# Optimization experiments

Measured on AMD Instinct MI355X. Metric: run time of the kernel, lower is better.

The kernel has to match this reference:

```python
import math
import jax
import jax.numpy as jnp
from jax import lax

D_MODEL = 1024
BATCH = 16
SEQ = 256
DEPTH = 4
DEC_BATCH = 2
DEC_SEQ = 1024
PAST_LEN = 256

F32 = jnp.float32
GRID_W = 64
N_ADA = 9
D_FF = 2816
GROUP_W = D_MODEL // 4
MIX_W = 4 * GROUP_W
CHUNK = 64
Q_BLOCK = 128
RMS_EPS = 1e-6

HG_HEADS = 4
HG_DK = GROUP_W // HG_HEADS
HG_DV = GROUP_W // HG_HEADS
HY_W = GROUP_W
HY_EMB = 33
HY_BANDS = (HY_EMB - 1) // 2
HY_FH = 64
HY_TARGET = 1e-2
HY_FAST = 0.3
HY_SLOW = 1.5
MLA_HEADS = 4
MLA_NOPE = 64
MLA_ROPE = 32
MLA_V = GROUP_W // MLA_HEADS
MLA_Q_LORA = 256
MLA_KV_LORA = 128
ROPE_BASE = 10000.0
GD_HEADS = 4
GD_DK = 64
GD_DV = GROUP_W // GD_HEADS

HG_COLS = 5 * GROUP_W
HY_COLS = 3 * HY_W
MLA_COLS = MLA_Q_LORA + MLA_KV_LORA + MLA_ROPE
GD_COLS = 4 * GROUP_W + 4 * GD_HEADS
IN_COLS = HG_COLS + HY_COLS + MLA_COLS + GD_COLS


def rms_norm(x, g):
    xf = x.astype(F32)
    y = xf * lax.rsqrt(jnp.mean(xf * xf, axis=-1, keepdims=True) + RMS_EPS)
    return (y * g.astype(F32)).astype(x.dtype)


def l2_norm(x):
    return x * lax.rsqrt(jnp.sum(x * x, axis=-1, keepdims=True) + 1e-6)


def heads(x, n):
    B, T, _ = x.shape
    return x.reshape(B, T, n, -1).transpose(0, 2, 1, 3)


def merge_heads(x):
    B, n, T, d = x.shape
    return x.transpose(0, 2, 1, 3).reshape(B, T, n * d)


def head_norm_gate(o, g_norm, gate):
    o = rms_norm(o.transpose(0, 2, 1, 3), g_norm)
    B, T, H, d = o.shape
    return o.reshape(B, T, H * d) * jax.nn.silu(gate)


def conv3_centred(x, w):
    xp = jnp.pad(x, ((0, 0), (1, 1), (0, 0)))
    return xp[:, :-2] * w[0] + xp[:, 1:-1] * w[1] + xp[:, 2:] * w[2]


def swiglu(h, w_gu, w_down):
    gate, up = jnp.split(h @ w_gu, 2, axis=-1)
    return (jax.nn.silu(gate) * up) @ w_down


def adaln(cond, w, b):
    return (jax.nn.silu(cond) @ w + b).reshape(cond.shape[0], N_ADA, D_MODEL)


def rope_tables(rows):
    T = rows * GRID_W
    row = jnp.repeat(jnp.arange(rows, dtype=F32), GRID_W)
    col = (jnp.arange(T) % GRID_W).astype(F32)
    pairs = MLA_ROPE // 4
    inv = ROPE_BASE ** (-jnp.arange(pairs, dtype=F32) / pairs)
    ang = jnp.concatenate([row[:, None] * inv, col[:, None] * inv], axis=-1)
    return jnp.cos(ang), jnp.sin(ang)


def apply_rope(x, cos, sin):
    xn, xr = x[..., :MLA_NOPE], x[..., MLA_NOPE:]
    x1, x2 = jnp.split(xr, 2, axis=-1)
    return jnp.concatenate([xn, x1 * cos - x2 * sin, x2 * cos + x1 * sin], axis=-1)


def attention(q, k, v, scale):
    B, H, T, dq = q.shape
    nb = T // Q_BLOCK
    qb = q.reshape(B, H, nb, Q_BLOCK, dq).transpose(2, 0, 1, 3, 4)

    def block(qi):
        s = jnp.einsum('bhqd,bhkd->bhqk', qi, k).astype(F32) * scale
        p = jax.nn.softmax(s, axis=-1)
        return jnp.einsum('bhqk,bhkd->bhqd', p.astype(v.dtype), v)

    o = lax.map(block, qb)
    return o.transpose(1, 2, 0, 3, 4).reshape(B, H, T, -1)


def hgrn2_chunk_scan(q, k, v, log_f, s0):
    B, H, T, dk = q.shape
    n = T // CHUNK
    q, k, v, log_f = (a.reshape(B, H, n, CHUNK, a.shape[-1]) for a in (q, k, v, log_f))
    b = jnp.cumsum(log_f, axis=3)
    causal = jnp.tril(jnp.ones((CHUNK, CHUNK), bool))
    rel = jnp.where(causal[:, :, None], b[:, :, :, :, None, :] - b[:, :, :, None, :, :], -jnp.inf)
    scores = jnp.einsum('bhnik,bhnjk,bhnijk->bhnij', q, k, jnp.exp(rel))
    o_intra = jnp.einsum('bhnij,bhnjv->bhniv', scores, v)
    q_in = q * jnp.exp(b)
    k_out = k * jnp.exp(b[:, :, :, -1:] - b)
    decay = jnp.exp(b[:, :, :, -1])

    def step(s, xs):
        qi, ki, vi, di = xs
        o = jnp.einsum('bhck,bhkv->bhcv', qi, s)
        s = s * di[..., None] + jnp.einsum('bhck,bhcv->bhkv', ki, vi)
        return s, o

    xs = tuple(jnp.moveaxis(a, 2, 0) for a in (q_in, k_out, v, decay))
    s_fin, o_inter = lax.scan(step, s0, xs)
    o = o_intra + jnp.moveaxis(o_inter, 0, 2)
    return o.reshape(B, H, T, -1), s_fin


def hgrn2_mixer(u, lb, g_norm, s0):
    q, i, g, z_f, z_b = jnp.split(u, 5, axis=-1)
    q = heads(q, HG_HEADS) * HG_DK ** -0.5
    v = heads(i, HG_HEADS)
    out = 0.0
    finals = []
    for d, z in enumerate((z_f, z_b)):
        log_f = heads(jnp.logaddexp(jnp.log(lb[d]), jnp.log1p(-lb[d]) + jax.nn.log_sigmoid(z)), HG_HEADS)
        k = -jnp.expm1(log_f)
        if d == 0:
            o, s = hgrn2_chunk_scan(q, k, v, log_f, s0[:, d])
        else:
            o, s = hgrn2_chunk_scan(jnp.flip(q, 2), jnp.flip(k, 2), jnp.flip(v, 2), jnp.flip(log_f, 2), s0[:, d])
            o = jnp.flip(o, 2)
        out = out + o
        finals.append(s)
    return head_norm_gate(out, g_norm.reshape(HG_HEADS, HG_DV), g), jnp.stack(finals, axis=1)


def hyena_filter(L, w1, b1, freq, w2, b2, w3):
    w1, b1, freq, w2, b2, w3 = (a.astype(F32) for a in (w1, b1, freq, w2, b2, w3))
    pos = jnp.arange(L, dtype=F32)
    t = pos / (L - 1)
    bands = jnp.linspace(1e-4, HY_BANDS - 1, HY_BANDS, dtype=F32)
    ang = (2.0 * math.pi / L) * pos[:, None] * bands[None, :]
    z = jnp.concatenate([t[:, None], jnp.cos(ang), -jnp.sin(ang)], axis=-1)
    h = jnp.sin(freq * (z @ w1 + b1))
    h = jnp.sin(freq * (h @ w2 + b2))
    h = h @ w3
    max_decay = math.log(HY_TARGET) / HY_FAST
    min_decay = math.log(HY_TARGET) / HY_SLOW
    deltas = jnp.linspace(min_decay, max_decay, HY_W, dtype=F32)
    window = jnp.exp(-t[:, None] * jnp.abs(deltas)[None, :])
    h_f, h_b = h[:, :HY_W] * window, h[:, HY_W:] * window
    return jnp.concatenate([h_f, jnp.zeros((1, HY_W), F32), jnp.flip(h_b[1:], axis=0)], axis=0)


def hyena_mixer(u, conv_w, conv_b, w1, b1, freq, w2, b2, w3, skip):
    B, T, _ = u.shape
    uc = conv3_centred(u, conv_w) + conv_b
    x0, x1, v = jnp.split(uc, 3, axis=-1)
    z = x1 * v
    filt = hyena_filter(T, w1, b1, freq, w2, b2, w3)
    y = jnp.fft.irfft(jnp.fft.rfft(z, n=2 * T, axis=1) * jnp.fft.rfft(filt, n=2 * T, axis=0)[None], n=2 * T, axis=1)[:, :T]
    return x0 * (y + z * skip)


def mla_keys_values(ckv, krope, w_kv_up):
    B, S, _ = ckv.shape
    kv = heads(ckv @ w_kv_up, MLA_HEADS)
    k_nope, v = kv[..., :MLA_NOPE], kv[..., MLA_NOPE:]
    k = jnp.concatenate([k_nope, jnp.broadcast_to(krope[:, None], (B, MLA_HEADS, S, MLA_ROPE))], axis=-1)
    return k, v


def mla_mixer(u, q_norm_a, w_q_up, kv_norm_a, w_kv_up, qk_norm, rope, ctx):
    cq, ckv, krope = jnp.split(u, [MLA_Q_LORA, MLA_Q_LORA + MLA_KV_LORA], axis=-1)
    q = heads(rms_norm(cq, q_norm_a) @ w_q_up, MLA_HEADS)
    ckv = rms_norm(ckv, kv_norm_a)
    k, v = mla_keys_values(ckv, krope, w_kv_up)
    q = rms_norm(q, qk_norm[0])
    k = rms_norm(k, qk_norm[1])
    if ctx is not None:
        q = apply_rope(q, rope[0], rope[1])
        k = apply_rope(k, rope[0], rope[1])
        kc, vc = mla_keys_values(ctx[0], ctx[1], w_kv_up)
        k = jnp.concatenate([k, rms_norm(kc, qk_norm[1])], axis=2)
        v = jnp.concatenate([v, vc], axis=2)
    o = attention(q, k, v, (MLA_NOPE + MLA_ROPE) ** -0.5)
    return merge_heads(o), ckv, krope


def gdn_chunk_scan(q, k, v, beta, log_a, s0):
    B, H, T, dk = q.shape
    n = T // CHUNK
    q, k, v = (a.reshape(B, H, n, CHUNK, a.shape[-1]) for a in (q, k, v))
    beta, log_a = (a.reshape(B, H, n, CHUNK) for a in (beta, log_a))
    G = jnp.cumsum(log_a, axis=-1)
    incl = jnp.tril(jnp.ones((CHUNK, CHUNK), bool))
    strict = jnp.tril(jnp.ones((CHUNK, CHUNK), F32), -1)
    decay = jnp.exp(jnp.where(incl, G[..., :, None] - G[..., None, :], -jnp.inf))
    kb = k * beta[..., None]
    lmat = jnp.einsum('bhnik,bhnjk->bhnij', kb, k) * decay * strict
    eye = jnp.eye(CHUNK, dtype=F32)
    tmat = lax.linalg.triangular_solve(eye + lmat, jnp.broadcast_to(eye, lmat.shape), left_side=True, lower=True, unit_diagonal=True)
    u_w = tmat @ (v * beta[..., None])
    w_w = tmat @ (kb * jnp.exp(G)[..., None])
    attn = jnp.einsum('bhnik,bhnjk->bhnij', q, k) * decay
    q_in = q * jnp.exp(G)[..., None]
    k_out = k * jnp.exp(G[..., -1:] - G)[..., None]
    a_last = jnp.exp(G[..., -1])

    def step(s, xs):
        qi, ki, wi, ui, ai, di = xs
        v_new = ui - wi @ s
        o = qi @ s + ai @ v_new
        s = s * di[..., None, None] + jnp.swapaxes(ki, -1, -2) @ v_new
        return s, o

    xs = tuple(jnp.moveaxis(a, 2, 0) for a in (q_in, k_out, w_w, u_w, attn, a_last))
    s_fin, o = lax.scan(step, s0, xs)
    return jnp.moveaxis(o, 0, 2).reshape(B, H, T, -1), s_fin


def gdn_mixer(u, conv_w, a_log, dt_bias, g_norm, s0):
    B, T, _ = u.shape
    qkv, g, ab = jnp.split(u, [3 * GROUP_W, 4 * GROUP_W], axis=-1)
    qkv = jax.nn.silu(conv3_centred(qkv, conv_w))
# ... rest of the reference not shown
```

## Files before the change

kernel.hip:

```cpp
#define REP_SCANC 2
#include <hip/hip_runtime.h>
#include <hip/hip_cooperative_groups.h>
#include <stdint.h>
#include <math.h>
#include <cstdio>
#include <type_traits>
namespace cg = cooperative_groups;

namespace pg8 {
#define PG8_LAS __attribute__((address_space(3)))
typedef unsigned short bf16_t;
typedef short bf16x8 __attribute__((ext_vector_type(8)));
typedef float f32x4 __attribute__((ext_vector_type(4)));
typedef unsigned u32x4 __attribute__((ext_vector_type(4)));
constexpr int BM = 256, BK = 64, HALF = 128, HTB = HALF * BK * 2  , STAGE_BYTES = 8 * HTB, NXCD = 8, WGM = 8;

__host__ __device__ __forceinline__ int lds_byte(int r, int c) { const int st = (r >> 4) * 2 + (c >> 5), rr = r & 15, cc = c & 31, ob = rr * 64 + cc * 2; return st * 1024 + (ob ^ (((ob >> 9) & 1) << 5)); }
__host__ __device__ __forceinline__ void stage_rc(int b, int& R, int& C) { const int st = b / 1024, sb = b % 1024, swz = sb ^ (((sb >> 9) & 1) << 5); R = (st >> 1) * 16 + swz / 64; C = (st & 1) * 32 + (swz % 64) / 2; }
__host__ __device__ __forceinline__ int perm32(int rho) { const int n = rho >> 4, i = rho & 15; return 8 * (i >> 2) + 4 * n + (i & 3); }

struct Unit { int pm, pn; };
struct Gemm { const bf16_t* A; const bf16_t* Bt; int M, N, K; };

struct StaticOrder {
// ... 228 lines not shown
                        v[4 * n + i] = g * __builtin_amdgcn_rcpf(1.f + __expf(-g)) * up; }
                u32x4 w; w.x = pg8::cvt_pk_bf16(v[0], v[1]); w.y = pg8::cvt_pk_bf16(v[2], v[3]); w.z = pg8::cvt_pk_bf16(v[4], v[5]); w.w = pg8::cvt_pk_bf16(v[6], v[7]);
                *(u32x4*)rowp = w;
            }
    }
};
struct EpiF32 {
    static constexpr bool PERM = false, AFTER_DRAIN = false;
    float* C; int ldc;
    __device__ __forceinline__ void operator()(const f32x4 (&acc)[2][2][4][2], const pg8::Unit& u, int wr, int wc, int fr, int fq) const {
        const int row0 = u.pm * 256 + wr * 64 + fr, col0 = u.pn * 256 + wc * 32 + 4 * fq;
#pragma unroll
        for (int ai = 0; ai < 2; ++ai)
#pragma unroll
            for (int m = 0; m < 4; ++m) { float* rowp = C + (size_t)(row0 + ai * 128 + m * 16) * ldc + col0;
#pragma unroll
                for (int bj = 0; bj < 2; ++bj)
#pragma unroll
                    for (int n = 0; n < 2; ++n) *(f32x4*)(rowp + bj * 128 + n * 16) = acc[ai][bj][m][n]; }
    }
};
struct EpiResid {
    static constexpr bool PERM = false, AFTER_DRAIN = false;
    float* X; const float* gate; float coef;
    __device__ __forceinline__ void operator()(const f32x4 (&acc)[2][2][4][2], const pg8::Unit& u, int wr, int wc, int fr, int fq) const {
        const int row0 = u.pm * 256 + wr * 64 + fr, col0 = u.pn * 256 + wc * 32 + 4 * fq;
        const float* g = gate + (size_t)panel_ci(u.pm) * NADA * D + col0;
        f32x4 gv[2][2];
#pragma unroll
        for (int bj = 0; bj < 2; ++bj)
#pragma unroll
            for (int n = 0; n < 2; ++n) gv[bj][n] = *(const f32x4*)(g + bj * 128 + n * 16) * coef;
#pragma unroll
        for (int ai = 0; ai < 2; ++ai)
#pragma unroll
            for (int m = 0; m < 4; ++m) { float* rowp = X + (size_t)(row0 + ai * 128 + m * 16) * D + col0;
#pragma unroll
                for (int bj = 0; bj < 2; ++bj)
#pragma unroll
                    for (int n = 0; n < 2; ++n) { f32x4* q = (f32x4*)(rowp + bj * 128 + n * 16); *q = *q + gv[bj][n] * acc[ai][bj][m][n]; } }
    }
};

__device__ __forceinline__ void ph_init(KP p) {
    const int tix = otid();
    const int n4 = M * D / 4, np4 = M_P * D / 4;
    for (int i = blockIdx.x * NTHREADS + tix; i < n4; i += gridDim.x * NTHREADS) {
        const float4 v = (i < np4) ? ((const float4*)p->x_prompt)[i] : ((const float4*)p->x_sample)[i - np4];
        ((float4*)p->X)[i] = v;
    }
}

__device__ __forceinline__ void ph_ada(KP p, LAS float* sc  ) {
    const int tix = otid();
    const int lane = tix & 63, wv = tix >> 6;
    for (int i = tix; i < 3 * 1024; i += NTHREADS) {
        const int ci = i >> 10, k = i & 1023;
        const float v = (ci == 0) ? p->c_ctx[k] : p->c[(ci - 1) * 1024 + k];
        sc[i] = siluf_(v);
    }
    __syncthreads();
    LAS float* part = sc + 3 * 1024;
    const int NJ = NADA * D, NG = DEPTH * (NJ / 64);
    const int trips = (NG + gridDim.x - 1) / gridDim.x;
    for (int it = 0; it < trips; ++it) {
        const int item = it * gridDim.x + blockIdx.x; const bool act = item < NG;
        const int l = act ? item / (NJ / 64) : 0, j = (act ? item % (NJ / 64) : 0) * 64 + lane;
        float a0 = 0.f, a1 = 0.f, a2 = 0.f;
        if (act) {
            const float* w = p->w_ada + (size_t)l * D * NJ + (size_t)(wv * 128) * NJ + j;
#pragma unroll 16
            for (int k = 0; k < 128; ++k) { const float wvv = w[(size_t)k * NJ]; const int kk = wv * 128 + k; a0 += sc[kk] * wvv; a1 += sc[1024 + kk] * wvv; a2 += sc[2048 + kk] * wvv; }
        }
// ... 231 lines not shown
    } else {
        const int h = part - 4;
        bf16x8 akv[4];
        if (!isctx) {
            const float* u = p->U + (size_t)(tok0 + tq) * INCP + MLA_OFF;
            float x[4][8]; float ss = 0.f;
#pragma unroll
            for (int s = 0; s < 4; ++s) { const f32x4 a = *(const f32x4*)(u + 256 + 32 * s + 8 * g), c = *(const f32x4*)(u + 256 + 32 * s + 8 * g + 4);
#pragma unroll
                for (int j = 0; j < 4; ++j) { x[s][j] = a[j]; x[s][4 + j] = c[j]; ss += a[j] * a[j] + c[j] * c[j]; } }
            ss = red_g(ss, lane);
            const float rstd = 1.0f / sqrtf(ss * (1.0f / 128.f) + RMS_EPS);
            float* oc = p->o_ckv + ((size_t)(b * DEPTH + l) * T_P + t0 + tq) * 128;
#pragma unroll
            for (int s = 0; s < 4; ++s) { const float* gn = p->kv_norm_a + l * 128 + 32 * s + 8 * g; float v[8];
#pragma unroll
                for (int j = 0; j < 8; ++j) v[j] = x[s][j] * rstd * gn[j];
                akv[s] = pack8(v);
                if (!sample && h == 0) { *(f32x4*)(oc + 32 * s + 8 * g) = (f32x4){v[0], v[1], v[2], v[3]}; *(f32x4*)(oc + 32 * s + 8 * g + 4) = (f32x4){v[4], v[5], v[6], v[7]}; } }
        } else {
            const float* cp = p->cache_ckv + ((size_t)(b * DEPTH + l) * PAST + t0 + tq) * 128;
#pragma unroll
            for (int s = 0; s < 4; ++s) { const f32x4 a = *(const f32x4*)(cp + 32 * s + 8 * g), c = *(const f32x4*)(cp + 32 * s + 8 * g + 4);
                const float v[8] = {a[0], a[1], a[2], a[3], c[0], c[1], c[2], c[3]}; akv[s] = pack8(v); }
        }
        float kr[2][4];
#pragma unroll
        for (int i = 0; i < 4; ++i)
#pragma unroll
            for (int tt = 0; tt < 2; ++tt) {
                const int tk = 4 * g + i;
                kr[tt][i] = isctx ? p->cache_krope[((size_t)(b * DEPTH + l) * PAST + t0 + tk) * 32 + 16 * tt + tq]
                                  : p->U[(size_t)(tok0 + tk) * INCP + MLA_OFF + 384 + 16 * tt + tq];
                if (!isctx && !sample && h == 0) p->o_krope[((size_t)(b * DEPTH + l) * T_P + t0 + tk) * 32 + 16 * tt + tq] = kr[tt][i];
            }
        const float* qn1 = p->qk_norm + (size_t)(l * 2 + 1) * 96;
        const bf16* Wkv = p->WKVT + (size_t)l * 512 * 128;
        const bool smp = isctx || sample;
        const int nk = smp ? NKS : T_P, key0 = (isctx ? T_S + t0 : t0) + 4 * g;
        bf16* Kbase = smp ? p->KBS + (size_t)(b * 4) * NKS * 96 : p->KBP + (size_t)(b * 4) * T_P * 96;
        bf16* Vbase = smp ? p->VTS + (size_t)(b * 4) * 64 * NKS : p->VTP + (size_t)(b * 4) * 64 * T_P;
        f32x4 c[8];
#pragma unroll
        for (int tile = 0; tile < 8; ++tile) { c[tile] = (f32x4){0.f, 0.f, 0.f, 0.f};
            const bf16* wr = Wkv + (size_t)(h * 128 + 16 * tile + tq) * 128 + 8 * g;
#pragma unroll
            for (int s = 0; s < 4; ++s) c[tile] = __builtin_amdgcn_mfma_f32_16x16x32_bf16(akv[s], *(const bf16x8*)(wr + 32 * s), c[tile], 0, 0, 0); }
#pragma unroll
        for (int i = 0; i < 4; ++i) {
            float ss = kr[0][i] * kr[0][i] + kr[1][i] * kr[1][i];
#pragma unroll
            for (int tile = 0; tile < 4; ++tile) ss += c[tile][i] * c[tile][i];
            ss = red16(ss, lane);
            const float rstd = 1.0f / sqrtf(ss * (1.0f / 96.f) + RMS_EPS);
            float v[6];
#pragma unroll
            for (int tile = 0; tile < 4; ++tile) v[tile] = c[tile][i] * rstd * qn1[16 * tile + tq];
            v[4] = kr[0][i] * rstd * qn1[64 + tq]; v[5] = kr[1][i] * rstd * qn1[80 + tq];
            if (rope) { const float x1 = v[4], x2 = v[5]; v[4] = x1 * cs[i] - x2 * sn[i]; v[5] = x2 * cs[i] + x1 * sn[i]; }
            bf16* ko = Kbase + ((size_t)h * nk + key0 + i) * 96 + tq;
#pragma unroll
            for (int tile = 0; tile < 6; ++tile) ko[16 * tile] = (bf16)f2bf(v[tile]);
        }
#pragma unroll
        for (int tile = 4; tile < 8; ++tile) {
            u32x2 w; w.x = pk2(c[tile][0], c[tile][1]); w.y = pk2(c[tile][2], c[tile][3]);
            *(u32x2*)(Vbase + ((size_t)h * 64 + 16 * (tile - 4) + tq) * nk + key0) = w;
        }
// ... 5 lines not shown
    const int r0 = run * 16;
    int ci, T, row0, t0, b; row_info(r0, ci, T, row0, t0, b);
    const bool first = (t0 == 0), last = (t0 + 16 == T);
    if (kind == 0) {
        const float* u = p->U + (size_t)r0 * INCP + GD_OFF + cg * 64 + lane;
        const float* cw = p->gdn_conv_w + (size_t)l * 3 * 768 + cg * 64 + lane;
        float uq[18], uk[18];
#pragma unroll
        for (int i = 0; i < 18; ++i) { const bool ok = !((i == 0 && first) || (i == 17 && last));
            uq[i] = ok ? u[(ptrdiff_t)(i - 1) * INCP] : 0.f; uk[i] = ok ? u[(ptrdiff_t)(i - 1) * INCP + 256] : 0.f; }
        const float q0 = cw[0], q1 = cw[768], q2 = cw[1536], k0 = cw[256], k1 = cw[768 + 256], k2 = cw[1536 + 256];
#pragma unroll
        for (int i = 0; i < 16; ++i) {
            const float vq = siluf_(q0 * uq[i] + q1 * uq[i + 1] + q2 * uq[i + 2]);
            const float vk = siluf_(k0 * uk[i] + k1 * uk[i + 1] + k2 * uk[i + 2]);
            const float sq = wave_sum(vq * vq, lane), sk = wave_sum(vk * vk, lane);
            p->GQ[(size_t)(r0 + i) * 256 + cg * 64 + lane] = vq * (1.0f / sqrtf(sq + 1e-6f)) * 0.125f;
            const float qn_ = vq * (1.0f / sqrtf(sq + 1e-6f)) * 0.125f, kn_ = vk * (1.0f / sqrtf(sk + 1e-6f));
            p->GK[(size_t)(r0 + i) * 256 + cg * 64 + lane] = kn_;
            p->GQB[(size_t)(r0 + i) * 256 + cg * 64 + lane] = (bf16)f2bf(qn_);
            p->GKB[(size_t)(r0 + i) * 256 + cg * 64 + lane] = (bf16)f2bf(kn_);
        }
    } else if (kind == 1) {
        const float* u = p->U + (size_t)r0 * INCP + GD_OFF + 512 + cg * 64 + lane;
        const float* cw = p->gdn_conv_w + (size_t)l * 3 * 768 + 512 + cg * 64 + lane;
        float uv[18];
#pragma unroll
        for (int i = 0; i < 18; ++i) { const bool ok = !((i == 0 && first) || (i == 17 && last)); uv[i] = ok ? u[(ptrdiff_t)(i - 1) * INCP] : 0.f; }
        const float w0 = cw[0], w1 = cw[768], w2 = cw[1536];
#pragma unroll
        for (int i = 0; i < 16; ++i) p->GV[(size_t)(r0 + i) * 256 + cg * 64 + lane] = siluf_(w0 * uv[i] + w1 * uv[i + 1] + w2 * uv[i + 2]);
        if (cg == 0 && lane < 8) {
            const float dtb = p->gdn_dt_bias[l * 8 + lane], na = -expf(p->gdn_a_log[l * 8 + lane]);
#pragma unroll
            for (int i = 0; i < 16; ++i) {
                const float* ua = p->U + (size_t)(r0 + i) * INCP + GD_OFF + 1024 + lane;
                const float x = ua[0] + dtb, bb = ua[8];
                const float sp = (x > 20.f) ? x : log1pf(expf(x));
                p->GA[(size_t)(r0 + i) * 8 + lane] = expf(na * sp);
                p->GLA[(size_t)(r0 + i) * 8 + lane] = na * sp;
                p->GBT[(size_t)(r0 + i) * 8 + lane] = sigmoidf_(bb);
            }
        }
    } else if (kind == 2) {
        const int c = cg * 64 + lane;
        const float* u = p->U + (size_t)r0 * INCP + HY_OFF + c;
        const float* cw = p->hy_conv_w + (size_t)l * 3 * 768 + c;
        const float* cb = p->hy_conv_b + (size_t)l * 768 + c;
        float u0[18], u1[18], u2[18];
#pragma unroll
        for (int i = 0; i < 18; ++i) { const bool ok = !((i == 0 && first) || (i == 17 && last));
            u0[i] = ok ? u[(ptrdiff_t)(i - 1) * INCP] : 0.f; u1[i] = ok ? u[(ptrdiff_t)(i - 1) * INCP + 256] : 0.f; u2[i] = ok ? u[(ptrdiff_t)(i - 1) * INCP + 512] : 0.f; }
        const float a0 = cw[0], a1 = cw[768], a2 = cw[1536], b0 = cw[256], b1 = cw[768 + 256], b2 = cw[1536 + 256], c0 = cw[512], c1 = cw[768 + 512], c2 = cw[1536 + 512];
        const float ba = cb[0], bb = cb[256], bc = cb[512];
#pragma unroll
        for (int i = 0; i < 16; ++i) {
            const float x0 = a0 * u0[i] + a1 * u0[i + 1] + a2 * u0[i + 2] + ba;
            const float x1 = b0 * u1[i] + b1 * u1[i + 1] + b2 * u1[i + 2] + bb;
            const float vv = c0 * u2[i] + c1 * u2[i + 1] + c2 * u2[i + 2] + bc;
            p->X0[(size_t)(r0 + i) * 256 + c] = x0;
            p->Z[(size_t)(r0 + i) * 256 + c] = x1 * vv;
        }
    } else {
        const int c = cg * 64 + lane;
        const float* u = p->U + (size_t)r0 * INCP + HG_OFF + c;
        const float lb0 = p->LB[(l * 2 + 0) * 256 + c], lb1 = p->LB[(l * 2 + 1) * 256 + c];
#pragma unroll
        for (int i = 0; i < 16; ++i) {
            const float q = u[(size_t)i * INCP], zf = u[(size_t)i * INCP + 768], zb = u[(size_t)i * INCP + 1024];
            p->HQ[(size_t)(r0 + i) * 256 + c] = q * 0.125f;
            p->HF[(size_t)(r0 + i) * 256 + c] = lb0 + (1.f - lb0) * sigmoidf_(zf);
            p->HF[((size_t)M + r0 + i) * 256 + c] = lb1 + (1.f - lb1) * sigmoidf_(zb);
        }
    }
}
__device__ __forceinline__ void ph_prep(KP p, int l) {
    const int tix = otid();
    const int lane = tix & 63, wv = tix >> 6;
    const int gw = wv * gridDim.x + blockIdx.x, NW = gridDim.x * 8;
    for (int it = gw; it < 3200 + 6144; it += NW) {
        if (it < 3072) mla_wave(p, l, it >> 3, it & 7, lane);
        else if (it < 3200) { const int j = it - 3072; mla_wave(p, l, 384 + (j >> 2), 4 + (j & 3), lane); }
        else { const int j = it - 3200; tok_wave(p, l, j >> 4, (j >> 2) & 3, j & 3, lane); }
    }
}

constexpr int NCS = 96, NITEM = NCS * 8;
constexpr int HCH = 32, NHCS = 192, NHITEM = NHCS * 8;
struct ChunkInfo { int seq, c, nch, T, row0; bool prompt; };
__device__ __forceinline__ ChunkInfo chunk_info(int cs) {
    ChunkInfo ci;
    if (cs < 64) { ci.seq = cs >> 2; ci.c = cs & 3; ci.nch = 4; ci.T = T_P; ci.row0 = ci.seq * T_P; ci.prompt = true; }
    else { const int j = cs - 64; ci.seq = 16 + (j >> 4); ci.c = j & 15; ci.nch = 16; ci.T = T_S; ci.row0 = M_P + (j >> 4) * T_S; ci.prompt = false; }
    return ci;
}
__device__ __forceinline__ int first_cs(int seq) { return seq < 16 ? seq * 4 : 64 + (seq - 16) * 16; }
__device__ __forceinline__ ChunkInfo hchunk_info(int cs) {
    ChunkInfo ci;
    if (cs < 128) { ci.seq = cs >> 3; ci.c = cs & 7; ci.nch = 8; ci.T = T_P; ci.row0 = ci.seq * T_P; ci.prompt = true; }
    else { const int j = cs - 128; ci.seq = 16 + (j >> 5); ci.c = j & 31; ci.nch = 32; ci.T = T_S; ci.row0 = M_P + (j >> 5) * T_S; ci.prompt = false; }
    return ci;
}
__device__ __forceinline__ int first_hcs(int seq) { return seq < 16 ? seq * 8 : 128 + (seq - 16) * 32; }

__device__ __forceinline__ void hgrn_passA(KP p, int item, int lane) {
// ... 17 lines not shown
    p->HD[(size_t)item * 64 + lane] = suf;
    f32x4* so = (f32x4*)(p->HS + (size_t)item * 4096 + lane * 64);
#pragma unroll
    for (int v = 0; v < 16; ++v) so[v] = (f32x4){S[4 * v], S[4 * v + 1], S[4 * v + 2], S[4 * v + 3]};
}
__device__ __forceinline__ void gdn_passA(KP p, int item, int half, int lane) {
    const int cs = item >> 3, dir = (item >> 2) & 1, h = item & 3;
    const ChunkInfo ci = chunk_info(cs);
    float S[64];
#pragma unroll
    for (int k = 0; k < 64; ++k) S[k] = (half && k == lane) ? 1.f : 0.f;
    for (int s = 0; s < 64; ++s) {
        const int g = ci.c * 64 + s, t = dir ? ci.T - 1 - g : g;
        const size_t r = (size_t)(ci.row0 + t);
        const float kv = p->GK[r * 256 + h * 64 + lane];
        const float vi = half ? 0.f : p->GV[r * 256 + h * 64 + lane];
        const float a = p->GA[r * 8 + dir * 4 + h], beta = p->GBT[r * 8 + dir * 4 + h];
        float kS = 0.f;
#pragma unroll
        for (int k = 0; k < 64; ++k) kS += bcast(kv, k) * S[k];
        const float cc = beta * (vi - a * kS);
#pragma unroll
        for (int k = 0; k < 64; ++k) S[k] = a * S[k] + bcast(kv, k) * cc;
    }
    float* so = (half ? p->GP : p->GS) + (size_t)item * 4096 + lane;
#pragma unroll
    for (int k = 0; k < 64; ++k) so[k * 64] = S[k];
}
template <int K0, int N, class F> __device__ __forceinline__ void sfor(F&& f) { if constexpr (K0 < N) { f(std::integral_constant<int, K0>{}); sfor<K0 + 1, N>(f); } }
__device__ __forceinline__ float perm_f(float v, int srclane) { return __builtin_bit_cast(float, __builtin_amdgcn_ds_bpermute(srclane << 2, __builtin_bit_cast(int, v))); }
__device__ __forceinline__ float rdl(float v, int k) { return __builtin_bit_cast(float, __builtin_amdgcn_readlane(__builtin_bit_cast(int, v), k)); }
__device__ __forceinline__ int gdn_row(const ChunkInfo& ci, int dir, int i) { const int g = ci.c * 64 + i; return ci.row0 + (dir ? ci.T - 1 - g : g); }

__device__ __forceinline__ void gdnL_wave(KP p, int item, int lane, LAS float* lm  ) {
    asm volatile("" : "+v"(lane));
    const int cs = item >> 3, dir = (item >> 2) & 1, h = item & 3;
    const ChunkInfo ci = chunk_info(cs);
    const int tq = lane & 15, g = lane >> 4;
    const int rl = gdn_row(ci, dir, lane);
    float G = p->GLA[(size_t)rl * 8 + dir * 4 + h];
    const float beta = p->GBT[(size_t)rl * 8 + dir * 4 + h];
#pragma unroll
    for (int o = 1; o < 64; o <<= 1) { const float t = perm_f(G, lane >= o ? lane - o : lane); if (lane >= o) G += t; }
    const float Glast = rdl(G, 63);
    const float eG = __expf(G);
    {
        bf16x8 kf[4][2], qf[4][2];
#pragma unroll
        for (int tt = 0; tt < 4; ++tt) { const size_t r = (size_t)gdn_row(ci, dir, 16 * tt + tq);
#pragma unroll
            for (int s = 0; s < 2; ++s) { kf[tt][s] = *(const bf16x8*)(p->GKB + r * 256 + h * 64 + 32 * s + 8 * g); qf[tt][s] = *(const bf16x8*)(p->GQB + r * 256 + h * 64 + 32 * s + 8 * g); } }
        bf16* att = p->ATT + (size_t)item * 4096;
#pragma unroll
        for (int rt = 0; rt < 4; ++rt)
#pragma unroll
            for (int ct = 0; ct <= rt; ++ct) {
                f32x4 kk = (f32x4){0.f, 0.f, 0.f, 0.f}, qk = (f32x4){0.f, 0.f, 0.f, 0.f};
#pragma unroll
                for (int s = 0; s < 2; ++s) { kk = __builtin_amdgcn_mfma_f32_16x16x32_bf16(kf[rt][s], kf[ct][s], kk, 0, 0, 0); qk = __builtin_amdgcn_mfma_f32_16x16x32_bf16(qf[rt][s], kf[ct][s], qk, 0, 0, 0); }
                const int j = 16 * ct + tq; const float Gj = perm_f(G, j);
#pragma unroll
                for (int r = 0; r < 4; ++r) { const int i = 16 * rt + 4 * g + r;
                    const float Gi = perm_f(G, i), bi = perm_f(beta, i);
                    const float dec = (j <= i) ? __expf(Gi - Gj) : 0.f;
                    lm[i * 64 + j] = (j < i) ? bi * kk[r] * dec : 0.f;
                    att[i * 64 + j] = (bf16)f2bf(qk[r] * dec); }
            }
    }
    asm volatile("s_waitcnt lgkmcnt(0)" ::: "memory");
#pragma unroll 1
    for (int which = 0; which < 2; ++which) {
        float X[64];
        const float* src = (which ? p->GK : p->GV) + h * 64 + lane;
        const float sc = which ? eG : 1.0f;
        const float bsc = beta * sc;
        sfor<0, 64>([&](auto ic) { constexpr int I = decltype(ic)::value; X[I] = rdl(bsc, I) * src[(size_t)gdn_row(ci, dir, I) * 256]; });
        sfor<1, 64>([&](auto ic) { constexpr int I = decltype(ic)::value;
            float a = X[I];
            sfor<0, (I + 3) / 4>([&](auto mc) { constexpr int M4 = decltype(mc)::value;
                const f32x4 l4 = *(const LAS f32x4*)(lm + I * 64 + 4 * M4);
                if constexpr (4 * M4 + 0 < I) a -= l4[0] * X[4 * M4 + 0];
                if constexpr (4 * M4 + 1 < I) a -= l4[1] * X[4 * M4 + 1];
                if constexpr (4 * M4 + 2 < I) a -= l4[2] * X[4 * M4 + 2];
                if constexpr (4 * M4 + 3 < I) a -= l4[3] * X[4 * M4 + 3]; });
            X[I] = a; });
        if (which == 0) { float* ub = p->UB + (size_t)item * 4096 + lane;
            sfor<0, 64>([&](auto ic) { constexpr int I = decltype(ic)::value; ub[I * 64] = X[I]; }); }
        else { bf16* wn = p->WN + (size_t)item * 4096 + lane;
            sfor<0, 64>([&](auto ic) { constexpr int I = decltype(ic)::value; wn[I * 64] = (bf16)f2bf(-X[I]); }); }
    }
    {
        bf16* qg = p->QG + (size_t)item * 4096 + lane;
        LAS bf16* kt = (LAS bf16*)lm;
        const float eo = __expf(Glast - G);
#pragma unroll 1
        for (int ib = 0; ib < 64; ib += 16) {
            float gq[16], gk[16];
#pragma unroll
            for (int i = 0; i < 16; ++i) { const size_t r = (size_t)gdn_row(ci, dir, ib + i); gq[i] = p->GQ[r * 256 + h * 64 + lane]; gk[i] = p->GK[r * 256 + h * 64 + lane]; }
#pragma unroll
            for (int i = 0; i < 16; ++i) { qg[(ib + i) * 64] = (bf16)f2bf(gq[i] * rdl(eG, ib + i)); kt[lane * 64 + ib + i] = (bf16)f2bf(gk[i] * rdl(eo, ib + i)); }
        }
        asm volatile("s_waitcnt lgkmcnt(0)" ::: "memory");
        u32x4* ko = (u32x4*)(p->KOT + (size_t)item * 4096);
#pragma unroll
        for (int it = 0; it < 8; ++it) ko[it * 64 + lane] = ((const LAS u32x4*)lm)[it * 64 + lane];
        if (lane == 0) p->EGL[item] = __expf(Glast);
        asm volatile("s_waitcnt lgkmcnt(0)" ::: "memory");
    }
}

__device__ __forceinline__ bf16x8 frag2(const bf16* p0) {
    const bf16x4 a = *(const bf16x4*)p0, b = *(const bf16x4*)(p0 + 16);
    bf16x8 f; f[0] = a[0]; f[1] = a[1]; f[2] = a[2]; f[3] = a[3]; f[4] = b[0]; f[5] = b[1]; f[6] = b[2]; f[7] = b[3]; return f;
}
__device__ __forceinline__ bf16x8 packC(const f32x4& t0, const f32x4& t1) { const float v[8] = {t0[0], t0[1], t0[2], t0[3], t1[0], t1[1], t1[2], t1[3]}; return pack8(v); }

struct GdnS1 { bf16x8 w[8]; f32x4 u[4]; };
__device__ __forceinline__ bf16x8 frag2o(const bf16* base  , int off) {
    const bf16x4 a = *(const bf16x4*)(base + off), b = *(const bf16x4*)(base + off + 16);
    bf16x8 f; f[0] = a[0]; f[1] = a[1]; f[2] = a[2]; f[3] = a[3]; f[4] = b[0]; f[5] = b[1]; f[6] = b[2]; f[7] = b[3]; return f;
}
__device__ __forceinline__ void gdnS_load1(GdnS1& o, KP p, size_t item, int lo, int uo) {
    const bf16* Wn = p->WN + item * 4096;
    const float* Ub = p->UB + item * 4096;
#pragma unroll
    for (int jt = 0; jt < 4; ++jt) { o.w[2 * jt] = frag2o(Wn, lo + (16 * jt) * 64); o.w[2 * jt + 1] = frag2o(Wn, lo + (16 * jt) * 64 + 32);
#pragma unroll
        for (int r = 0; r < 4; ++r) o.u[jt][r] = Ub[uo + (16 * jt + r) * 64]; }
}
__device__ __forceinline__ void gdnS_wave(KP p, int l, int sdh, int ct, int lane) {
    asm volatile("" : "+v"(lane));
    const int tq = lane & 15, g = lane >> 4;
    const int lo = tq * 64 + 4 * g, uo = (4 * g) * 64 + 16 * ct + tq;
    const int seq = sdh >> 3, dir = (sdh >> 2) & 1, h = sdh & 3;
    const bool prompt = seq < 16; const int nch = prompt ? 4 : 16, cs0 = first_cs(seq);
    f32x4 s[4];
    {
        const float* s0 = p->state_gdn + ((size_t)(((prompt ? 0 : seq - 16) * DEPTH + l) * 2 + dir) * 4 + h) * 4096 + 16 * ct + tq;
#pragma unroll
// ... 39 lines not shown
        o[2] = __builtin_amdgcn_mfma_f32_16x16x32_bf16(af[2], bV0, o[2], 0, 0, 0);
        o[2] = __builtin_amdgcn_mfma_f32_16x16x32_bf16(af[3], bV1, o[2], 0, 0, 0);
        o[3] = __builtin_amdgcn_mfma_f32_16x16x32_bf16(af[4], bV0, o[3], 0, 0, 0);
        o[3] = __builtin_amdgcn_mfma_f32_16x16x32_bf16(af[5], bV1, o[3], 0, 0, 0);
        if (c + 1 < nch || prompt) {
#pragma unroll
            for (int dt = 0; dt < 4; ++dt) {
                f32x4 a = s[dt] * egl;
                a = __builtin_amdgcn_mfma_f32_16x16x32_bf16(kf[2 * dt], bV0, a, 0, 0, 0);
                a = __builtin_amdgcn_mfma_f32_16x16x32_bf16(kf[2 * dt + 1], bV1, a, 0, 0, 0);
                s[dt] = a;
            }
        }
#pragma unroll
        for (int it = 0; it < 4; ++it)
#pragma unroll
            for (int r = 0; r < 4; ++r) { const size_t row = (size_t)gdn_row(ci, dir, 16 * it + 4 * g + r);
                p->OG[((size_t)dir * M + row) * 256 + h * 64 + 16 * ct + tq] = o[it][r]; }
    }
    if (prompt) {
        float* so = p->o_sgd + ((size_t)((seq * DEPTH + l) * 2 + dir) * 4 + h) * 4096 + 16 * ct + tq;
#pragma unroll
        for (int rt = 0; rt < 4; ++rt)
#pragma unroll
            for (int r = 0; r < 4; ++r) so[(16 * rt + 4 * g + r) * 64] = s[rt][r];
    }
}

__device__ __forceinline__ void ph_scanA(KP p, LAS unsigned char* lds) {
    const int tix = otid();
    const int lane = tix & 63, wv = tix >> 6;
    LAS float* lm = (LAS float*)(lds + wv * 16384);
    const int gw = wv * gridDim.x + blockIdx.x;
    const int NW = gridDim.x * 8, NIT = NITEM + NHITEM;
#pragma unroll 1
    for (int rnd = 0, it = gw; it < NIT; ++rnd) {
        if (it < NITEM) gdnL_wave(p, it, lane, lm);
        else hgrn_passA(p, it - NITEM, lane);
        it = (rnd == 0) ? NW + (NW - 1 - gw) : it + NW;
    }
}

template <int NCH>
__device__ __forceinline__ float hgrn_passB_elem(KP p, int cs0, int dir, int h, int k, int kvx, float s) {
    float loc[NCH], dd[NCH];
#pragma unroll
    for (int c = 0; c < NCH; ++c) { const size_t item = (size_t)((cs0 + c) * 2 + dir) * 4 + h; loc[c] = p->HS[item * 4096 + kvx]; dd[c] = p->HD[item * 64 + k]; }
#pragma unroll
    for (int c = 0; c < NCH; ++c) { const size_t item = (size_t)((cs0 + c) * 2 + dir) * 4 + h; p->HS2[item * 4096 + kvx] = s; s = dd[c] * s + loc[c]; }
    return s;
}
__device__ __forceinline__ void hgrn_passB(KP p, int l, int gt, int gn) {
    for (int e = gt; e < 18 * 8 * 4096; e += gn) {
        const int sdh = e >> 12, kvx = e & 4095, k = kvx >> 6;
        const int seq = sdh >> 3, dir = (sdh >> 2) & 1, h = sdh & 3;
        if (seq < 16) {
            const float s = hgrn_passB_elem<8>(p, first_hcs(seq), dir, h, k, kvx, 0.f);
            p->o_shg[((size_t)((seq * DEPTH + l) * 2 + dir) * 4 + h) * 4096 + kvx] = s;
        } else {
            const float s0 = p->state_hgrn[((size_t)(((seq - 16) * DEPTH + l) * 2 + dir) * 4 + h) * 4096 + kvx];
            (void)hgrn_passB_elem<32>(p, first_hcs(seq), dir, h, k, kvx, s0);
        }
    }
}
__device__ __forceinline__ void split8(const float (&x)[8], bf16x8& hi, bf16x8& lo) {
    float h[8], r[8];
#pragma unroll
    for (int j = 0; j < 8; ++j) { h[j] = __builtin_bit_cast(float, f2bf(x[j]) << 16); r[j] = x[j] - h[j]; }
    hi = pack8(h); lo = pack8(r);
}
__device__ __forceinline__ void gdn_passB_wave(KP p, int l, int sdh, int ct, int lane) {
// ... 29 lines not shown
#pragma unroll
                for (int ks = 0; ks < 2; ++ks) {
                    const float* pr = Pm + (16 * rt + tq) * 64 + 32 * ks + 4 * g;
                    const f32x4 a0 = *(const f32x4*)pr, a1 = *(const f32x4*)(pr + 16);
                    const float x[8] = {a0[0], a0[1], a0[2], a0[3], a1[0], a1[1], a1[2], a1[3]};
                    bf16x8 ah, al; split8(x, ah, al);
                    acc[rt] = __builtin_amdgcn_mfma_f32_16x16x32_bf16(ah, bh[ks], acc[rt], 0, 0, 0);
                    acc[rt] = __builtin_amdgcn_mfma_f32_16x16x32_bf16(ah, bl[ks], acc[rt], 0, 0, 0);
                    acc[rt] = __builtin_amdgcn_mfma_f32_16x16x32_bf16(al, bh[ks], acc[rt], 0, 0, 0);
                }
#pragma unroll
            for (int rt = 0; rt < 4; ++rt) s[rt] = acc[rt];
        }
    }
    if (prompt) {
        float* so = p->o_sgd + ((size_t)((seq * DEPTH + l) * 2 + dir) * 4 + h) * 4096 + 16 * ct + tq;
#pragma unroll
        for (int rt = 0; rt < 4; ++rt)
#pragma unroll
            for (int r = 0; r < 4; ++r) so[(16 * rt + 4 * g + r) * 64] = s[rt][r];
    }
}

__device__ __forceinline__ void hgrn_passC(KP p, int item, int lane) {
    asm volatile("" : "+v"(lane));
    const int cs = item >> 3, dir = (item >> 2) & 1, h = item & 3;
    const ChunkInfo ci = hchunk_info(cs);
    float S[64];
    {
        const float* s0 = p->HS2 + (size_t)item * 4096 + lane;
#pragma unroll
        for (int k = 0; k < 64; ++k) S[k] = s0[k * 64];
    }
    for (int s = 0; s < HCH; ++s) {
        const int g = ci.c * HCH + s, t = dir ? ci.T - 1 - g : g;
        const size_t r = (size_t)(ci.row0 + t);
        const float fv = p->HF[((size_t)dir * M + r) * 256 + h * 64 + lane];
        const float qv = p->HQ[r * 256 + h * 64 + lane];
        const float vi = p->U[r * INCP + HG_OFF + 256 + h * 64 + lane];
        float o = 0.f;
#pragma unroll
        for (int k = 0; k < 64; ++k) {
            const float fk = bcast(fv, k);
            S[k] = fk * (S[k] - vi) + vi;
            o += bcast(qv, k) * S[k];
        }
        p->OH[((size_t)dir * M + r) * 256 + h * 64 + lane] = o;
    }
}
__device__ __forceinline__ void gdn_passC(KP p, int item, int lane) {
    const int cs = item >> 3, dir = (item >> 2) & 1, h = item & 3;
    const ChunkInfo ci = chunk_info(cs);
    float S[64];
    {
        const float* s0 = p->GS2 + (size_t)item * 4096 + lane;
#pragma unroll
        for (int k = 0; k < 64; ++k) S[k] = s0[k * 64];
    }
    for (int s = 0; s < 64; ++s) {
        const int g = ci.c * 64 + s, t = dir ? ci.T - 1 - g : g;
        const size_t r = (size_t)(ci.row0 + t);
        const float qv = p->GQ[r * 256 + h * 64 + lane], kv = p->GK[r * 256 + h * 64 + lane], vi = p->GV[r * 256 + h * 64 + lane];
        const float a = p->GA[r * 8 + dir * 4 + h], beta = p->GBT[r * 8 + dir * 4 + h];
        float kS = 0.f;
#pragma unroll
        for (int k = 0; k < 64; ++k) kS += bcast(kv, k) * S[k];
        const float cc = beta * (vi - a * kS);
        float o = 0.f;
#pragma unroll
        for (int k = 0; k < 64; ++k) { S[k] = a * S[k] + bcast(kv, k) * cc; o += bcast(qv, k) * S[k]; }
        p->OG[((size_t)dir * M + r) * 256 + h * 64 + lane] = o;
    }
}
__device__ __forceinline__ void ph_scanC(KP p) {
    const int tix = otid();
    const int lane = tix & 63, wv = tix >> 6;
    for (int it = wv * gridDim.x + blockIdx.x; it < NHITEM; it += gridDim.x * 8) hgrn_passC(p, it, lane);
}

struct KVFrag { bf16x8 k[2][3]; bf16x4 v[4][2]; };
// ... 85 lines not shown
        const float* gp = G + (size_t)(t0 - sn - 15 + T) * 256;
#pragma unroll
        for (int i = 0; i < 31; ++i) tapn[i] = gp[(size_t)i * 256];
#pragma unroll
        for (int j = 0; j < 16; ++j) zn[j] = Zp[(size_t)(sn + j) * 256];
#pragma unroll
        for (int i = 0; i < 16; ++i)
#pragma unroll
            for (int j = 0; j < 16; ++j) acc[i] += tap[i - j + 15] * z[j];
#pragma unroll
        for (int i = 0; i < 31; ++i) tap[i] = tapn[i];
#pragma unroll
        for (int j = 0; j < 16; ++j) z[j] = zn[j];
    }
    const float skip = p->hy_skip[l * 256 + c];
#pragma unroll
    for (int i = 0; i < 16; ++i) {
        const size_t r = (size_t)(row0 + t0 + i);
        const float zz = p->Z[r * 256 + c];
        p->OCAT[r * D + 256 + c] = (bf16)f2bf(p->X0[r * 256 + c] * (acc[i] + zz * skip));
    }
}

__device__ __forceinline__ void ph_mixB(KP p, int l) {
    const int tix = otid();
    const int lane = tix & 63, wv = tix >> 6;
    hgrn_passB(p, l, blockIdx.x * NTHREADS + tix, gridDim.x * NTHREADS);
    const int gw = wv * gridDim.x + blockIdx.x;
    for (int it = gw; it < 576 + 3072; it += gridDim.x * 8) {
        if (it < 64) gdnS_wave(p, l, 128 + (it >> 2), it & 3, lane);
        else if (it < 576) gdnS_wave(p, l, (it - 64) >> 2, it & 3, lane);
        else { const int j = it - 576;
            if (j < 512) attn_wave(p, 1024 + j, lane);
            else if (j < 1024) hyena_wave(p, l, 1024 + (j - 512), lane);
            else if (j < 2048) hyena_wave(p, l, j - 1024, lane);
            else attn_wave(p, j - 2048, lane); }
    }
}
__device__ __forceinline__ void ph_athy(KP p, int l) {
    const int tix = otid();
    const int lane = tix & 63, wv = tix >> 6;
    for (int j = wv * gridDim.x + blockIdx.x; j < 3072; j += gridDim.x * 8) {
        if (j < 512) attn_wave(p, 1024 + j, lane);
        else if (j < 1024) hyena_wave(p, l, 1024 + (j - 512), lane);
        else if (j < 2048) hyena_wave(p, l, j - 1024, lane);
        else attn_wave(p, j - 2048, lane);
    }
}

__device__ __forceinline__ void ph_headnorm(KP p, int l) {
    const int tix = otid();
    const int lane = tix & 63, wv = tix >> 6;
    for (int item = wv * gridDim.x + blockIdx.x; item < (M / 4) * 8; item += gridDim.x * 8) {
        const int r0 = (item >> 3) * 4, which = (item >> 2) & 1, h = item & 3;
        const int c = h * 64 + lane;
        const float* O = which ? p->OG : p->OH;
        const float gn = which ? p->gdn_norm[l * 64 + lane] : p->hgrn_norm[l * 256 + c];
        float o[4], gt[4];
#pragma unroll
        for (int i = 0; i < 4; ++i) {
            o[i] = O[(size_t)(r0 + i) * 256 + c] + O[((size_t)M + r0 + i) * 256 + c];
            gt[i] = which ? p->U[(size_t)(r0 + i) * INCP + GD_OFF + 768 + c] : p->U[(size_t)(r0 + i) * INCP + HG_OFF + 512 + c];
        }
#pragma unroll
        for (int i = 0; i < 4; ++i) {
            const float ss = wave_sum(o[i] * o[i], lane);
            const float rstd = 1.0f / sqrtf(ss * (1.0f / 64.f) + RMS_EPS);
            p->OCAT[(size_t)(r0 + i) * D + (which ? 768 : 0) + c] = (bf16)f2bf(o[i] * rstd * gn * siluf_(gt[i]));
// ... 260 lines not shown
```

Measured before the change: 3.675 ms.

## Batch loads ahead of stores, split GDN L work per wave, prefetch HGRN scan inputs

```diff
diff --git a/kernel.hip b/kernel.hip
--- a/kernel.hip
+++ b/kernel.hip
@@ -284,13 +284,21 @@
 #pragma unroll
             for (int n = 0; n < 2; ++n) gv[bj][n] = *(const f32x4*)(g + bj * 128 + n * 16) * coef;
 #pragma unroll
-        for (int ai = 0; ai < 2; ++ai)
-#pragma unroll
-            for (int m = 0; m < 4; ++m) { float* rowp = X + (size_t)(row0 + ai * 128 + m * 16) * D + col0;
+        for (int ai = 0; ai < 2; ++ai) {
+            f32x4 xv[4][2][2];
+#pragma unroll
+            for (int m = 0; m < 4; ++m)
 #pragma unroll
                 for (int bj = 0; bj < 2; ++bj)
 #pragma unroll
-                    for (int n = 0; n < 2; ++n) { f32x4* q = (f32x4*)(rowp + bj * 128 + n * 16); *q = *q + gv[bj][n] * acc[ai][bj][m][n]; } }
+                    for (int n = 0; n < 2; ++n) xv[m][bj][n] = *(const f32x4*)(X + (size_t)(row0 + ai * 128 + m * 16) * D + col0 + bj * 128 + n * 16);
+#pragma unroll
+            for (int m = 0; m < 4; ++m)
+#pragma unroll
+                for (int bj = 0; bj < 2; ++bj)
+#pragma unroll
+                    for (int n = 0; n < 2; ++n) *(f32x4*)(X + (size_t)(row0 + ai * 128 + m * 16) * D + col0 + bj * 128 + n * 16) = xv[m][bj][n] + gv[bj][n] * acc[ai][bj][m][n];
+        }
     }
 };
 
@@ -588,8 +596,13 @@
                 const int tk = 4 * g + i;
                 kr[tt][i] = isctx ? p->cache_krope[((size_t)(b * DEPTH + l) * PAST + t0 + tk) * 32 + 16 * tt + tq]
                                   : p->U[(size_t)(tok0 + tk) * INCP + MLA_OFF + 384 + 16 * tt + tq];
-                if (!isctx && !sample && h == 0) p->o_krope[((size_t)(b * DEPTH + l) * T_P + t0 + tk) * 32 + 16 * tt + tq] = kr[tt][i];
             }
+        if (!isctx && !sample && h == 0) {
+#pragma unroll
+            for (int i = 0; i < 4; ++i)
+#pragma unroll
+                for (int tt = 0; tt < 2; ++tt) p->o_krope[((size_t)(b * DEPTH + l) * T_P + t0 + 4 * g + i) * 32 + 16 * tt + tq] = kr[tt][i];
+        }
         const float* qn1 = p->qk_norm + (size_t)(l * 2 + 1) * 96;
         const bf16* Wkv = p->WKVT + (size_t)l * 512 * 128;
         const bool smp = isctx || sample;
@@ -661,14 +674,16 @@
         for (int i = 0; i < 16; ++i) p->GV[(size_t)(r0 + i) * 256 + cg * 64 + lane] = siluf_(w0 * uv[i] + w1 * uv[i + 1] + w2 * uv[i + 2]);
         if (cg == 0 && lane < 8) {
             const float dtb = p->gdn_dt_bias[l * 8 + lane], na = -expf(p->gdn_a_log[l * 8 + lane]);
+            float xa[16], xb[16];
+#pragma unroll
+            for (int i = 0; i < 16; ++i) { const float* ua = p->U + (size_t)(r0 + i) * INCP + GD_OFF + 1024 + lane; xa[i] = ua[0]; xb[i] = ua[8]; }
 #pragma unroll
             for (int i = 0; i < 16; ++i) {
-                const float* ua = p->U + (size_t)(r0 + i) * INCP + GD_OFF + 1024 + lane;
-                const float x = ua[0] + dtb, bb = ua[8];
+                const float x = xa[i] + dtb;
                 const float sp = (x > 20.f) ? x : log1pf(expf(x));
                 p->GA[(size_t)(r0 + i) * 8 + lane] = expf(na * sp);
                 p->GLA[(size_t)(r0 + i) * 8 + lane] = na * sp;
-                p->GBT[(size_t)(r0 + i) * 8 + lane] = sigmoidf_(bb);
+                p->GBT[(size_t)(r0 + i) * 8 + lane] = sigmoidf_(xb[i]);
             }
         }
     } else if (kind == 2) {
@@ -694,12 +709,14 @@
         const int c = cg * 64 + lane;
         const float* u = p->U + (size_t)r0 * INCP + HG_OFF + c;
         const float lb0 = p->LB[(l * 2 + 0) * 256 + c], lb1 = p->LB[(l * 2 + 1) * 256 + c];
+        float q[16], zf[16], zb[16];
+#pragma unroll
+        for (int i = 0; i < 16; ++i) { q[i] = u[(size_t)i * INCP]; zf[i] = u[(size_t)i * INCP + 768]; zb[i] = u[(size_t)i * INCP + 1024]; }
 #pragma unroll
         for (int i = 0; i < 16; ++i) {
-            const float q = u[(size_t)i * INCP], zf = u[(size_t)i * INCP + 768], zb = u[(size_t)i * INCP + 1024];
-            p->HQ[(size_t)(r0 + i) * 256 + c] = q * 0.125f;
-            p->HF[(size_t)(r0 + i) * 256 + c] = lb0 + (1.f - lb0) * sigmoidf_(zf);
-            p->HF[((size_t)M + r0 + i) * 256 + c] = lb1 + (1.f - lb1) * sigmoidf_(zb);
+            p->HQ[(size_t)(r0 + i) * 256 + c] = q[i] * 0.125f;
+            p->HF[(size_t)(r0 + i) * 256 + c] = lb0 + (1.f - lb0) * sigmoidf_(zf[i]);
+            p->HF[((size_t)M + r0 + i) * 256 + c] = lb1 + (1.f - lb1) * sigmoidf_(zb[i]);
         }
     }
 }
@@ -783,7 +800,7 @@
 __device__ __forceinline__ float rdl(float v, int k) { return __builtin_bit_cast(float, __builtin_amdgcn_readlane(__builtin_bit_cast(int, v), k)); }
 __device__ __forceinline__ int gdn_row(const ChunkInfo& ci, int dir, int i) { const int g = ci.c * 64 + i; return ci.row0 + (dir ? ci.T - 1 - g : g); }
 
-__device__ __forceinline__ void gdnL_wave(KP p, int item, int lane, LAS float* lm  ) {
+__device__ __forceinline__ void gdnL_wave(KP p, int item, int which, int lane, LAS float* lm  ) {
     asm volatile("" : "+v"(lane));
     const int cs = item >> 3, dir = (item >> 2) & 1, h = item & 3;
     const ChunkInfo ci = chunk_info(cs);
@@ -815,12 +832,11 @@
                     const float Gi = perm_f(G, i), bi = perm_f(beta, i);
                     const float dec = (j <= i) ? __expf(Gi - Gj) : 0.f;
                     lm[i * 64 + j] = (j < i) ? bi * kk[r] * dec : 0.f;
-                    att[i * 64 + j] = (bf16)f2bf(qk[r] * dec); }
+                    if (which == 0) att[i * 64 + j] = (bf16)f2bf(qk[r] * dec); }
             }
     }
     asm volatile("s_waitcnt lgkmcnt(0)" ::: "memory");
-#pragma unroll 1
-    for (int which = 0; which < 2; ++which) {
+    {
         float X[64];
         const float* src = (which ? p->GK : p->GV) + h * 64 + lane;
         const float sc = which ? eG : 1.0f;
@@ -844,19 +860,30 @@
         bf16* qg = p->QG + (size_t)item * 4096 + lane;
         LAS bf16* kt = (LAS bf16*)lm;
         const float eo = __expf(Glast - G);
+        if (which == 0) {
 #pragma unroll 1
-        for (int ib = 0; ib < 64; ib += 16) {
-            float gq[16], gk[16];
-#pragma unroll
-            for (int i = 0; i < 16; ++i) { const size_t r = (size_t)gdn_row(ci, dir, ib + i); gq[i] = p->GQ[r * 256 + h * 64 + lane]; gk[i] = p->GK[r * 256 + h * 64 + lane]; }
-#pragma unroll
-            for (int i = 0; i < 16; ++i) { qg[(ib + i) * 64] = (bf16)f2bf(gq[i] * rdl(eG, ib + i)); kt[lane * 64 + ib + i] = (bf16)f2bf(gk[i] * rdl(eo, ib + i)); }
-        }
-        asm volatile("s_waitcnt lgkmcnt(0)" ::: "memory");
-        u32x4* ko = (u32x4*)(p->KOT + (size_t)item * 4096);
-#pragma unroll
-        for (int it = 0; it < 8; ++it) ko[it * 64 + lane] = ((const LAS u32x4*)lm)[it * 64 + lane];
-        if (lane == 0) p->EGL[item] = __expf(Glast);
+            for (int ib = 0; ib < 64; ib += 16) {
+                float gq[16];
+#pragma unroll
+                for (int i = 0; i < 16; ++i) { const size_t r = (size_t)gdn_row(ci, dir, ib + i); gq[i] = p->GQ[r * 256 + h * 64 + lane]; }
+#pragma unroll
+                for (int i = 0; i < 16; ++i) qg[(ib + i) * 64] = (bf16)f2bf(gq[i] * rdl(eG, ib + i));
+            }
+        } else {
+#pragma unroll 1
+            for (int ib = 0; ib < 64; ib += 16) {
+                float gk[16];
+#pragma unroll
+                for (int i = 0; i < 16; ++i) { const size_t r = (size_t)gdn_row(ci, dir, ib + i); gk[i] = p->GK[r * 256 + h * 64 + lane]; }
+#pragma unroll
+                for (int i = 0; i < 16; ++i) kt[lane * 64 + ib + i] = (bf16)f2bf(gk[i] * rdl(eo, ib + i));
+            }
+            asm volatile("s_waitcnt lgkmcnt(0)" ::: "memory");
+            u32x4* ko = (u32x4*)(p->KOT + (size_t)item * 4096);
+#pragma unroll
+            for (int it = 0; it < 8; ++it) ko[it * 64 + lane] = ((const LAS u32x4*)lm)[it * 64 + lane];
+            if (lane == 0) p->EGL[item] = __expf(Glast);
+        }
         asm volatile("s_waitcnt lgkmcnt(0)" ::: "memory");
     }
 }
@@ -962,11 +989,11 @@
     const int lane = tix & 63, wv = tix >> 6;
     LAS float* lm = (LAS float*)(lds + wv * 16384);
     const int gw = wv * gridDim.x + blockIdx.x;
-    const int NW = gridDim.x * 8, NIT = NITEM + NHITEM;
+    const int NW = gridDim.x * 8, NIT = 2 * NITEM + NHITEM;
 #pragma unroll 1
     for (int rnd = 0, it = gw; it < NIT; ++rnd) {
-        if (it < NITEM) gdnL_wave(p, it, lane, lm);
-        else hgrn_passA(p, it - NITEM, lane);
+        if (it < 2 * NITEM) gdnL_wave(p, it >> 1, it & 1, lane, lm);
+        else hgrn_passA(p, it - 2 * NITEM, lane);
         it = (rnd == 0) ? NW + (NW - 1 - gw) : it + NW;
     }
 }
@@ -1062,12 +1089,12 @@
 #pragma unroll
         for (int k = 0; k < 64; ++k) S[k] = s0[k * 64];
     }
+    auto rowof = [&](int s) { const int g = ci.c * HCH + s; return (size_t)(ci.row0 + (dir ? ci.T - 1 - g : g)); };
+    size_t r = rowof(0);
+    float fv = p->HF[((size_t)dir * M + r) * 256 + h * 64 + lane], qv = p->HQ[r * 256 + h * 64 + lane], vi = p->U[r * INCP + HG_OFF + 256 + h * 64 + lane];
     for (int s = 0; s < HCH; ++s) {
-        const int g = ci.c * HCH + s, t = dir ? ci.T - 1 - g : g;
-        const size_t r = (size_t)(ci.row0 + t);
-        const float fv = p->HF[((size_t)dir * M + r) * 256 + h * 64 + lane];
-        const float qv = p->HQ[r * 256 + h * 64 + lane];
-        const float vi = p->U[r * INCP + HG_OFF + 256 + h * 64 + lane];
+        const size_t rn = rowof(s + 1 < HCH ? s + 1 : s);
+        const float fn = p->HF[((size_t)dir * M + rn) * 256 + h * 64 + lane], qn = p->HQ[rn * 256 + h * 64 + lane], vn = p->U[rn * INCP + HG_OFF + 256 + h * 64 + lane];
         float o = 0.f;
 #pragma unroll
         for (int k = 0; k < 64; ++k) {
@@ -1076,6 +1103,7 @@
             o += bcast(qv, k) * S[k];
         }
         p->OH[((size_t)dir * M + r) * 256 + h * 64 + lane] = o;
+        r = rn; fv = fn; qv = qn; vi = vn;
     }
 }
 __device__ __forceinline__ void gdn_passC(KP p, int item, int lane) {
@@ -1227,8 +1255,8 @@
         else if (it < 576) gdnS_wave(p, l, (it - 64) >> 2, it & 3, lane);
         else { const int j = it - 576;
             if (j < 512) attn_wave(p, 1024 + j, lane);
-            else if (j < 1024) hyena_wave(p, l, 1024 + (j - 512), lane);
-            else if (j < 2048) hyena_wave(p, l, j - 1024, lane);
+            else if (j < 1024) { __builtin_amdgcn_s_setprio(2); hyena_wave(p, l, 1024 + (j - 512), lane); __builtin_amdgcn_s_setprio(0); }
+            else if (j < 2048) { __builtin_amdgcn_s_setprio(1); hyena_wave(p, l, j - 1024, lane); __builtin_amdgcn_s_setprio(0); }
             else attn_wave(p, j - 2048, lane); }
     }
 }
```

Measured after the change: 3.621 ms. No clear change (-1.5%).
